# Performance work log

Hardware: AMD Instinct MI355X
Metric: run time of the kernel (lower is better)

The kernel has to match this reference:

```python
import math
import jax, jax.numpy as jnp
from jax import lax
import numpy as np

D_MODEL = 2048
BATCH = 1
SEQ = 8192
DEPTH = 2
DEC_BATCH = 16
DEC_SEQ = 2048

PLE_DIM = 256
GRID_W = 64
QBLK = 128
N_BRANCH = 4
H_A = 4
DK_A = 64
DV_A = 128
H_B = 4
Q_RANK_B = 512
KV_RANK_B = 512
DN_B = 128
DR_B = 64
DV_B = 128
H_C = 4
KV_C = 2
DH_C = 128
H_D = 4
DH_D = 128
DILATIONS = ((128, 1), (512, 4), (2048, 16))
N_DIL = 3
BRANCH_W = 512
D_FF = 4 * D_MODEL
N_BUCKETS = 32
REL_MAX_DIST = 1024
N_BIAS_HEADS = H_A + N_DIL * H_D
ROPE_THETA = 10000.0
NORM_EPS = 1e-6
NEG_INF = -1e30
IN_SIZES = (H_A * 2 * DK_A, H_A * 2 * DK_A, H_A * DV_A,
            Q_RANK_B, KV_RANK_B, DR_B,
            H_C * DH_C, KV_C * DH_C, KV_C * DH_C,
            N_DIL * H_D * DH_D, H_D * DH_D, H_D * DH_D)
IN_SPLITS = tuple(int(s) for s in np.cumsum(IN_SIZES)[:-1])
IN_WIDTH = int(sum(IN_SIZES))


def rms_norm(x, g):
    xf = x.astype(jnp.float32)
    y = xf * lax.rsqrt(jnp.mean(xf * xf, axis=-1, keepdims=True) + NORM_EPS)
    return (y * g).astype(x.dtype)


def rel_bucket(rel):
    half = N_BUCKETS // 2
    exact = half // 2
    n = jnp.abs(rel)
    nf = jnp.maximum(n, 1).astype(jnp.float32)
    large = exact + (jnp.log(nf / exact) / math.log(REL_MAX_DIST / exact) * (half - exact)).astype(jnp.int32)
    large = jnp.minimum(large, half - 1)
    return jnp.where(rel > 0, half, 0) + jnp.where(n < exact, n, large)


def rope(x, pos):
    d = x.shape[-1]
    half = d // 2
    inv = jnp.power(ROPE_THETA, -2.0 * jnp.arange(half, dtype=jnp.float32) / d)
    ang = pos[:, None] * inv[None, :]
    cos = jnp.cos(ang)[:, None, :]
    sin = jnp.sin(ang)[:, None, :]
    x1 = x[..., :half].astype(jnp.float32)
    x2 = x[..., half:].astype(jnp.float32)
    return jnp.concatenate([x1 * cos - x2 * sin, x2 * cos + x1 * sin], axis=-1).astype(x.dtype)


def axial_rope(x, row, col):
    half = x.shape[-1] // 2
    return jnp.concatenate([rope(x[..., :half], row), rope(x[..., half:], col)], axis=-1)


def dense_attention(q, k, v, bias_tbl, scale):
    B, S, Hk, G, dk = q.shape
    T = k.shape[1]
    nb = S // QBLK
    qb = q.reshape(B, nb, QBLK, Hk, G, dk).transpose(1, 0, 2, 3, 4, 5)
    kpos = jnp.arange(T, dtype=jnp.int32)

    def one(args):
        qblk, idx = args
        s = jnp.einsum('bqhgd,bkhd->bhgqk', qblk, k, preferred_element_type=jnp.float32) * scale
        if bias_tbl is not None:
            qpos = idx * QBLK + jnp.arange(QBLK, dtype=jnp.int32)
            bucket = rel_bucket(kpos[None, :] - qpos[:, None])
            s = s + bias_tbl[bucket].transpose(2, 3, 0, 1)
        p = jax.nn.softmax(s, axis=-1)
        return jnp.einsum('bhgqk,bkhd->bqhgd', p.astype(v.dtype), v)

    o = lax.map(one, (qb, jnp.arange(nb, dtype=jnp.int32)))
    return o.transpose(1, 0, 2, 3, 4, 5).reshape(B, S, Hk, G, v.shape[-1])


def dilated_band_attention(q, k, v, window, dil, bias_tbl, scale):
    B, S, H, d = q.shape
    half = window // (2 * dil)
    L = S // dil
    nb = -(-L // half)
    Lp = nb * half

    def to_sub(x):
        return x.reshape(B, L, dil, H, x.shape[-1]).transpose(0, 2, 1, 3, 4)

    qs = jnp.pad(to_sub(q), ((0, 0), (0, 0), (0, Lp - L), (0, 0), (0, 0))).reshape(B, dil, nb, half, H, d)

    def key_blocks(x):
        xp = jnp.pad(to_sub(x), ((0, 0), (0, 0), (half, Lp - L + half), (0, 0), (0, 0)))
        xb = xp.reshape(B, dil, nb + 2, half, H, x.shape[-1])
        return jnp.concatenate([xb[:, :, :-2], xb[:, :, 1:-1], xb[:, :, 2:]], axis=3)

    kb = key_blocks(k)
    vb = key_blocks(v)
    s = jnp.einsum('brnqhd,brnkhd->brnhqk', qs, kb, preferred_element_type=jnp.float32) * scale
    qi = jnp.arange(half, dtype=jnp.int32)[:, None]
    kj = jnp.arange(3 * half, dtype=jnp.int32)[None, :]
    rel = kj - half - qi
    bias = bias_tbl[rel_bucket(rel * dil)].transpose(2, 0, 1)
    kpos = (jnp.arange(nb, dtype=jnp.int32)[:, None] - 1) * half + kj
    valid = (kpos >= 0) & (kpos < L)
    mask = (jnp.abs(rel) <= half)[None] & valid[:, None, :]
    s = jnp.where(mask[:, None], s + bias, NEG_INF)
    lse = jax.nn.logsumexp(s, axis=-1)
    p = jnp.exp(s - lse[..., None])
    o = jnp.einsum('brnhqk,brnkhd->brnqhd', p.astype(v.dtype), vb)
    o = o.reshape(B, dil, Lp, H, d)[:, :, :L].transpose(0, 2, 1, 3, 4).reshape(B, S, H, d)
    lse = lse.transpose(0, 1, 2, 4, 3).reshape(B, dil, Lp, H)[:, :, :L].transpose(0, 2, 1, 3).reshape(B, S, H)
    return o, lse


def diff_attention(aq, ak, av, q_g, k_g, lq1, lk1, lq2, lk2, out_g, bias_tbl, lam_init):
    B, S, _ = aq.shape
    q = rms_norm(aq.reshape(B, S, H_A, 2, DK_A), q_g)
    k = rms_norm(ak.reshape(B, S, H_A, 2, DK_A), k_g)
    v = av.reshape(B, S, H_A, DV_A)
    tbl = bias_tbl[:, :, None]
    o1 = dense_attention(q[:, :, :, 0, None], k[:, :, :, 0], v, tbl, DK_A ** -0.5)
    o2 = dense_attention(q[:, :, :, 1, None], k[:, :, :, 1], v, tbl, DK_A ** -0.5)
    lam = (jnp.exp(jnp.sum(lq1.astype(jnp.float32) * lk1.astype(jnp.float32)))
           - jnp.exp(jnp.sum(lq2.astype(jnp.float32) * lk2.astype(jnp.float32))) + lam_init)
    o = (o1 - lam.astype(o1.dtype) * o2)[:, :, :, 0]
    o = rms_norm(o, out_g) * (1.0 - lam_init)
    return o.reshape(B, S, H_A * DV_A)


def latent_attention(cq, ckv, kr, cq_g, ckv_g, w_uq, w_ukv, q_g, k_g, pos):
    B, S, _ = cq.shape
    q = (rms_norm(cq, cq_g) @ w_uq).reshape(B, S, H_B, DN_B + DR_B)
    kv = (rms_norm(ckv, ckv_g) @ w_ukv).reshape(B, S, H_B, DN_B + DV_B)
    k_nope = kv[..., :DN_B]
    v = kv[..., DN_B:]
    k = jnp.concatenate([k_nope, jnp.broadcast_to(kr[:, :, None, :], (B, S, H_B, DR_B))], axis=-1)
    q = rms_norm(q, q_g)
    k = rms_norm(k, k_g)
    q = jnp.concatenate([q[..., :DN_B], rope(q[..., DN_B:], pos)], axis=-1)
    k = jnp.concatenate([k[..., :DN_B], rope(k[..., DN_B:], pos)], axis=-1)
    o = dense_attention(q[:, :, :, None], k, v, None, (DN_B + DR_B) ** -0.5)
    return o.reshape(B, S, H_B * DV_B)


def axial_gqa(cq, ck, cv, q_g, k_g, row, col):
    B, S, _ = cq.shape
    q = axial_rope(rms_norm(cq.reshape(B, S, H_C, DH_C), q_g), row, col)
    k = axial_rope(rms_norm(ck.reshape(B, S, KV_C, DH_C), k_g), row, col)
    v = cv.reshape(B, S, KV_C, DH_C)
    o = dense_attention(q.reshape(B, S, KV_C, H_C // KV_C, DH_C), k, v, None, DH_C ** -0.5)
    return o.reshape(B, S, H_C * DH_C)


def dilated_mixture(dq, dk, dv, q_g, k_g, bias_tbl):
    B, S, _ = dq.shape
    q = rms_norm(dq.reshape(B, S, N_DIL, H_D, DH_D), q_g)
    k = rms_norm(dk.reshape(B, S, H_D, DH_D), k_g)
    v = dv.reshape(B, S, H_D, DH_D)
    outs = []
    lses = []
    for g, (window, dil) in enumerate(DILATIONS):
        o, l = dilated_band_attention(q[:, :, g], k, v, window, dil,
                                      bias_tbl[:, g * H_D:(g + 1) * H_D], DH_D ** -0.5)
        outs.append(o)
        lses.append(l)
    w = jax.nn.softmax(jnp.stack(lses), axis=0)
    o = jnp.einsum('gbsh,gbshd->bshd', w.astype(v.dtype), jnp.stack(outs))
    return o.reshape(B, S, H_D * DH_D)


def setup_inputs(seed: int = 0) -> dict:
    key = jax.random.key(seed)
    ks = iter(jax.random.split(key, 40))
    f32 = jnp.float32

    def nrm(shape, scale):
        return jax.random.normal(next(ks), shape, f32) * scale

    def gain(shape):
        return 1.0 + 0.1 * jax.random.normal(next(ks), shape, f32)

    return {
        'x_prompt': nrm((BATCH, SEQ, D_MODEL), 1.0),
        'x_sample': nrm((DEC_BATCH, DEC_SEQ, D_MODEL), 1.0),
        'p_prompt': nrm((DEPTH, BATCH, SEQ, PLE_DIM), 1.0),
        'p_sample': nrm((DEPTH, DEC_BATCH, DEC_SEQ, PLE_DIM), 1.0),
        'rel_bias': nrm((N_BUCKETS, N_BIAS_HEADS), 0.5),
        'norm_mix': gain((DEPTH, D_MODEL)),
        'w_in': nrm((DEPTH, D_MODEL, IN_WIDTH), D_MODEL ** -0.5),
        'a_q_norm': gain((DEPTH, DK_A)),
        'a_k_norm': gain((DEPTH, DK_A)),
        'a_lambda_q1': nrm((DEPTH, DK_A), 0.1),
        'a_lambda_k1': nrm((DEPTH, DK_A), 0.1),
        'a_lambda_q2': nrm((DEPTH, DK_A), 0.1),
        'a_lambda_k2': nrm((DEPTH, DK_A), 0.1),
        'a_out_norm': gain((DEPTH, DV_A)),
        'b_cq_norm': gain((DEPTH, Q_RANK_B)),
        'b_ckv_norm': gain((DEPTH, KV_RANK_B)),
        'b_w_uq': nrm((DEPTH, Q_RANK_B, H_B * (DN_B + DR_B)), Q_RANK_B ** -0.5),
        'b_w_ukv': nrm((DEPTH, KV_RANK_B, H_B * (DN_B + DV_B)), KV_RANK_B ** -0.5),
        'b_q_norm': gain((DEPTH, DN_B + DR_B)),
        'b_k_norm': gain((DEPTH, DN_B + DR_B)),
        'c_q_norm': gain((DEPTH, DH_C)),
        'c_k_norm': gain((DEPTH, DH_C)),
        'd_q_norm': gain((DEPTH, DH_D)),
        'd_k_norm': gain((DEPTH, DH_D)),
        'w_gate': nrm((DEPTH, N_BRANCH, D_MODEL, D_MODEL), D_MODEL ** -0.5),
        'w_branch': nrm((DEPTH, N_BRANCH, BRANCH_W, D_MODEL), BRANCH_W ** -0.5),
        'w_out': nrm((DEPTH, D_MODEL, D_MODEL), D_MODEL ** -0.5),
        'norm_ffn': gain((DEPTH, D_MODEL)),
        'w_ff1': nrm((DEPTH, D_MODEL, D_FF), D_MODEL ** -0.5),
        'w_ff2': nrm((DEPTH, D_FF, D_MODEL), D_FF ** -0.5),
        'norm_ple': gain((DEPTH, D_MODEL)),
        'w_ple_gate': nrm((DEPTH, D_MODEL, D_MODEL), D_MODEL ** -0.5),
        'w_ple_proj': nrm((DEPTH, PLE_DIM, D_MODEL), PLE_DIM ** -0.5),
    }


def reference(x_prompt, x_sample, p_prompt, p_sample, rel_bias, norm_mix, w_in,
# ... rest of the reference not shown
```

## Files before the change

### kernel.hip

```cpp
#include <hip/hip_runtime.h>
#include <hip/hip_cooperative_groups.h>
#include <cstdio>
#include <cstdint>
namespace cg = cooperative_groups;

#ifndef COOP
#define COOP 1
#endif
#ifndef ATTN_V2
#define ATTN_V2 1
#endif

#define LAS __attribute__((address_space(3)))
typedef unsigned short bf16_t;
typedef short bf16x8 __attribute__((ext_vector_type(8)));
typedef float f32x4 __attribute__((ext_vector_type(4)));
typedef float f32x16 __attribute__((ext_vector_type(16)));
typedef unsigned u32x4 __attribute__((ext_vector_type(4)));
typedef unsigned u32x2 __attribute__((ext_vector_type(2)));
typedef float f32x4u __attribute__((ext_vector_type(4), aligned(4)));

constexpr int DM = 2048, TALL = 40960, TP = 8192, SS = 2048;
constexpr int NP = 5120;
constexpr int TCM = 24576;
constexpr int NVT = 1280;
constexpr int DFF = 8192;
constexpr int PC_AQ = 0, PC_AK = 512, PC_BCQ = 1024, PC_BCKV = 1536, PC_CQ = 2048, PC_CK = 2560, PC_DQ = 2816, PC_DK = 4352, PC_BKR = 4864;
constexpr float LOG2E = 1.4426950408889634f;
constexpr float EPS = 1e-6f;
constexpr int TABA_N = 16384, TABA_OFF = 8192, TABD_N = 2304, TABD_OFF = 1152;

constexpr size_t MiB = 1u << 20;
constexpr size_t WS_CTL = 0;
constexpr size_t WS_TABA = 64 * 1024;
constexpr size_t WS_TABD = 384 * 1024;
constexpr size_t WS_W = 1 * MiB;
constexpr size_t WO_IN = 0;
constexpr size_t WO_INV = WO_IN + (size_t)NP * 2048 * 2;
constexpr size_t WO_G = WO_INV + (size_t)NVT * 2048 * 2;
constexpr size_t WO_B = WO_G + (size_t)8192 * 2048 * 2;
constexpr size_t WO_O = WO_B + (size_t)8192 * 512 * 2;
constexpr size_t WO_1 = WO_O + (size_t)2048 * 2048 * 2;
constexpr size_t WO_2 = WO_1 + (size_t)8192 * 2048 * 2;
constexpr size_t WO_PG = WO_2 + (size_t)2048 * 8192 * 2;
constexpr size_t WO_PP = WO_PG + (size_t)2048 * 2048 * 2;
constexpr size_t WO_UQ = WO_PP + (size_t)2048 * 256 * 2;
constexpr size_t WO_UKN = WO_UQ + (size_t)768 * 512 * 2;
constexpr size_t WO_UKV = WO_UKN + (size_t)512 * 512 * 2;
constexpr size_t WO_END = WO_UKV + (size_t)512 * 512 * 2;
static_assert(WO_END <= 148 * MiB, "weights");
constexpr size_t WS_H = WS_W + 148 * MiB;
constexpr size_t WS_R1 = WS_H + (size_t)TCM * 2048 * 2;
constexpr size_t R1_PROJ = 0;
constexpr size_t R1_VT = R1_PROJ + (size_t)TCM * NP * 2;
constexpr size_t R1_QB = R1_VT + (size_t)NVT * TCM * 2;
constexpr size_t R1_KB = R1_QB + (size_t)TCM * 768 * 2;
constexpr size_t R1_VTB = R1_KB + (size_t)TCM * 768 * 2;
constexpr size_t R1_END = R1_VTB + (size_t)512 * TCM * 2;
static_assert(R1_END >= (size_t)TCM * 8192 * 2, "Y / FFH overlay");
constexpr size_t WS_R2 = WS_R1 + R1_END;
constexpr size_t WS_R3 = WS_R2 + (size_t)TCM * 2048 * 4;
constexpr size_t WS_END = WS_R3 + (size_t)TCM * 2048 * 2;

constexpr int LDS_BYTES = 147456;

typedef float f32x2_t __attribute__((ext_vector_type(2))); typedef __bf16 bf16x2_t __attribute__((ext_vector_type(2)));
__device__ __forceinline__ unsigned cvt_pk_bf16(float lo, float hi) { f32x2_t v = {lo, hi}; bf16x2_t b = __builtin_convertvector(v, bf16x2_t); return __builtin_bit_cast(unsigned, b); }
__device__ __forceinline__ float bf_lo(unsigned u) { return __uint_as_float(u << 16); }
// ... 1 lines not shown
__device__ __forceinline__ float wave_sum(float v) {
#pragma unroll
    for (int o = 1; o < 64; o <<= 1) v += __shfl_xor(v, o);
    return v;
}
__device__ __forceinline__ float sigmoidf_fast(float x) { return __builtin_amdgcn_rcpf(1.0f + __builtin_amdgcn_exp2f(-x * LOG2E)); }
__device__ __forceinline__ const float* xrow_ptr(const float* s0, const float* s1, int m) { return m < TP ? s0 + (size_t)m * DM : s1 + (size_t)(m - TP) * DM; }

namespace pg8 {
constexpr int BM = 256, BK = 64, HALF = 128, HTB = HALF * BK * 2, STAGE_BYTES = 8 * HTB, NXCD = 8, WGM = 8;
__host__ __device__ __forceinline__ int lds_byte(int r, int c) { const int st = (r >> 4) * 2 + (c >> 5), rr = r & 15, cc = c & 31, ob = rr * 64 + cc * 2; return st * 1024 + (ob ^ (((ob >> 9) & 1) << 5)); }
__host__ __device__ __forceinline__ void stage_rc(int b, int& R, int& C) { const int st = b / 1024, sb = b % 1024, swz = sb ^ (((sb >> 9) & 1) << 5); R = (st >> 1) * 16 + swz / 64; C = (st & 1) * 32 + (swz % 64) / 2; }
__host__ __device__ __forceinline__ int perm32(int rho) { const int n = rho >> 4, i = rho & 15; return 8 * (i >> 2) + 4 * n + (i & 3); }

struct Unit { int pm, pn; long aoff; };
struct Gemm { const bf16_t* A; const bf16_t* Bt; int lda, ldb, K; };

struct Order {
    int nM, nN, nwg, G, c, rep, adiv; long astep;
    __device__ void init(int nM_, int nN_, int G_, int c_, int rep_, int adiv_, long astep_) { nM = nM_; nN = nN_; nwg = nM * nN; G = G_; c = c_; rep = rep_; adiv = adiv_; astep = astep_; }
    __device__ bool next(int i, Unit& u) const {
        const int t = i / rep, sub = i - t * rep;
        const long L = (long)t * G + c; if (L >= nwg) return false;
        int wgid = (int)L; { const int q = nwg / NXCD, r = nwg % NXCD, xcd = wgid % NXCD, off = wgid / NXCD; wgid = (xcd < r ? xcd * (q + 1) : r * (q + 1) + (xcd - r) * q) + off; }
        const int nig = WGM * nN, gid = wgid / nig, fm = gid * WGM, gsz = (nM - fm) < WGM ? (nM - fm) : WGM;
        u.pm = fm + ((wgid % nig) % gsz); const int pn = (wgid % nig) / gsz; u.pn = pn + sub * nN; u.aoff = (long)(pn / adiv) * astep; return true;
    }
};

enum { EK_BF16 = 0, EK_SPLIT192 = 1, EK_RELU2 = 2, EK_GATE = 3, EK_RES = 4, EK_PLE = 5 };
struct Epi {
    static constexpr bool PERM = true;
    int kind; bf16_t* O; long ldc; const bf16_t* Y; float* part; const float* xs0; const float* xs1; float* xout; int m0;
    __device__ __forceinline__ void operator()(const f32x4 (&acc)[2][2][4][2], const Unit& u, int wr, int wc, int fr, int fq) const {
        const int row0 = u.pm * BM + wr * 64 + fr, col0 = u.pn * BM + wc * 32 + 8 * fq;
        if (kind <= EK_RELU2) {
#pragma unroll
            for (int ai = 0; ai < 2; ++ai)
#pragma unroll
                for (int m = 0; m < 4; ++m) { const int row = row0 + ai * HALF + m * 16;
#pragma unroll
                    for (int bj = 0; bj < 2; ++bj) { int col = col0 + bj * HALF; f32x4 v0 = acc[ai][bj][m][0], v1 = acc[ai][bj][m][1];
                        if (kind == EK_RELU2) {
#pragma unroll
                            for (int e = 0; e < 4; ++e) { float a = fmaxf(v0[e], 0.f), b = fmaxf(v1[e], 0.f); v0[e] = a * a; v1[e] = b * b; } }
                        if (kind == EK_SPLIT192) col = (col >> 7) * 192 + (col & 127);
                        u32x4 w; w.x = cvt_pk_bf16(v0[0], v0[1]); w.y = cvt_pk_bf16(v0[2], v0[3]); w.z = cvt_pk_bf16(v1[0], v1[1]); w.w = cvt_pk_bf16(v1[2], v1[3]);
                        *(u32x4*)(O + (size_t)row * ldc + col) = w; } }
        } else if (kind == EK_GATE) {
            const int oc = u.pn * 64 + wc * 16 + 4 * fq;
#pragma unroll
            for (int ai = 0; ai < 2; ++ai)
#pragma unroll
                for (int m = 0; m < 4; ++m) { const int row = row0 + ai * HALF + m * 16;
                    const bf16_t* yp = Y + (size_t)row * 8192 + oc;
                    f32x4 r = (f32x4){0.f, 0.f, 0.f, 0.f};
#pragma unroll
                    for (int b = 0; b < 4; ++b) { const u32x2 y = *(const u32x2*)(yp + b * 2048); const f32x4 v = acc[ai][b >> 1][m][b & 1];
                        r[0] += sigmoidf_fast(v[0]) * bf_lo(y.x); r[1] += sigmoidf_fast(v[1]) * bf_hi(y.x); r[2] += sigmoidf_fast(v[2]) * bf_lo(y.y); r[3] += sigmoidf_fast(v[3]) * bf_hi(y.y); }
                    u32x2 w; w.x = cvt_pk_bf16(r[0], r[1]); w.y = cvt_pk_bf16(r[2], r[3]);
                    *(u32x2*)(O + (size_t)row * 2048 + oc) = w; }
        } else {
#pragma unroll
            for (int ai = 0; ai < 2; ++ai)
#pragma unroll
                for (int m = 0; m < 4; ++m) { const int row = row0 + ai * HALF + m * 16; const int gm = m0 + row;
                    const float* xs = xrow_ptr(xs0, xs1, gm); float* xo = xout + (size_t)gm * DM;
#pragma unroll
                    for (int bj = 0; bj < 2; ++bj) { const int col = col0 + bj * HALF; f32x4 v0 = acc[ai][bj][m][0], v1 = acc[ai][bj][m][1];
                        const f32x4 x0 = *(const f32x4*)(xs + col), x1 = *(const f32x4*)(xs + col + 4);
                        if (kind == EK_PLE) { const u32x4 y = *(const u32x4*)(Y + (size_t)row * 2048 + col);
                            v0[0] = sigmoidf_fast(v0[0]) * bf_lo(y.x); v0[1] = sigmoidf_fast(v0[1]) * bf_hi(y.x); v0[2] = sigmoidf_fast(v0[2]) * bf_lo(y.y); v0[3] = sigmoidf_fast(v0[3]) * bf_hi(y.y);
                            v1[0] = sigmoidf_fast(v1[0]) * bf_lo(y.z); v1[1] = sigmoidf_fast(v1[1]) * bf_hi(y.z); v1[2] = sigmoidf_fast(v1[2]) * bf_lo(y.w); v1[3] = sigmoidf_fast(v1[3]) * bf_hi(y.w); }
                        *(f32x4*)(xo + col) = x0 + v0; *(f32x4*)(xo + col + 4) = x1 + v1; } }
        }
    }
};

template <bool ALIGN_EPI = true>
__device__ __forceinline__ void gemm_phase(LAS unsigned char* lds, const Gemm g, const Order& S, const Epi& E, const int tid) {
    const int wid = __builtin_amdgcn_readfirstlane(tid >> 6), lane = tid & 63, wr = wid >> 2, wc = wid & 3, fr = lane & 15, fq = lane >> 4;
    const int K = g.K, nt = K / BK;
    unsigned voffA[2], voffB[2];
#pragma unroll
    for (int i = 0; i < 2; ++i) { int R, C; stage_rc(tid * 16 + i * 8192, R, C); const int Rb = Epi::PERM ? ((R & ~31) + perm32(R & 31)) : R;
        voffA[i] = (unsigned)(R * g.lda + C) * 2u; voffB[i] = (unsigned)(Rb * g.ldb + C) * 2u; }
    const size_t kstep = (size_t)(BK * 2);
    const size_t hstA = (size_t)HALF * g.lda * 2, hstB = (size_t)HALF * g.ldb * 2;
    const size_t tstA = 2 * hstA, tstB = 2 * hstB;
    const unsigned ldsw = (unsigned)wid * 1024u;
    const int aoff = lds_byte(wr * 64 + fr, fq * 8), boff = lds_byte(wc * 32 + fr, fq * 8);
#define PG8_SA(b, h) (((b) * 2 + (h)) * HTB)
#define PG8_SB(b, h) ((4 + (b) * 2 + (h)) * HTB)
#define PG8_STAGE(bufoff, gbase, voff) do { _Pragma("unroll") for (int _i = 0; _i < 2; ++_i) \
        __builtin_amdgcn_global_load_lds((const unsigned*)((const char*)(gbase) + (voff)[_i]), (LAS unsigned*)(lds + (bufoff) + ldsw + _i * 8192), 16, 0, 0); } while (0)
#define PG8_LDA(dst, b, h) do { _Pragma("unroll") for (int m = 0; m < 4; ++m) _Pragma("unroll") for (int k = 0; k < 2; ++k) dst[m][k] = *(const LAS bf16x8*)(lds + PG8_SA(b, h) + aoff + m * 2048 + k * 1024); } while (0)
#define PG8_LDB(dst, b, h) do { _Pragma("unroll") for (int n = 0; n < 2; ++n) _Pragma("unroll") for (int k = 0; k < 2; ++k) dst[n][k] = *(const LAS bf16x8*)(lds + PG8_SB(b, h) + boff + n * 2048 + k * 1024); } while (0)
#define PG8_MMA(ai, bj, At, Bt) do { __builtin_amdgcn_s_setprio(1); _Pragma("unroll") for (int m = 0; m < 4; ++m) _Pragma("unroll") for (int n = 0; n < 2; ++n) _Pragma("unroll") for (int k = 0; k < 2; ++k) \
        acc[ai][bj][m][n] = __builtin_amdgcn_mfma_f32_16x16x32_bf16(Bt[n][k], At[m][k], acc[ai][bj][m][n], 0, 0, 0); __builtin_amdgcn_s_setprio(0); } while (0)
#define PG8_WAIT_V(n) asm volatile("s_waitcnt vmcnt(" #n ")" ::: "memory")
#define PG8_WAIT_L(n) asm volatile("s_waitcnt lgkmcnt(" #n ")" ::: "memory")
#define PG8_BAR __builtin_amdgcn_s_barrier()
#define PG8_SCHED __builtin_amdgcn_sched_barrier(0)
    Unit cur, nxt; int ui = 0;
    if (!S.next(0, cur)) return;
    f32x4 acc[2][2][4][2];
#pragma unroll
// ... 45 lines not shown
    PG8_WAIT_V(0);
    if constexpr (!ALIGN_EPI) { if (wr == 0) PG8_BAR; }
    PG8_BAR;
#undef PG8_SA
#undef PG8_SB
#undef PG8_STAGE
#undef PG8_LDA
#undef PG8_LDB
#undef PG8_MMA
#undef PG8_WAIT_V
#undef PG8_WAIT_L
#undef PG8_BAR
#undef PG8_SCHED
}
}

struct Args { const float* in[33]; float* out; unsigned char* ws; int ph_lo, ph_hi; };
enum { I_XP = 0, I_XS, I_PP, I_PS, I_RELB, I_NMIX, I_WIN, I_AQN, I_AKN, I_ALQ1, I_ALK1, I_ALQ2, I_ALK2, I_AON, I_BCQN, I_BCKVN, I_BWUQ, I_BWUKV, I_BQN, I_BKN,
       I_CQN, I_CKN, I_DQN, I_DKN, I_WG, I_WB, I_WO, I_NFFN, I_W1, I_W2, I_NPLE, I_WPG, I_WPP };

__device__ __forceinline__ int rel_bucket(int rel) {
    const int n = rel < 0 ? -rel : rel;
    const float nf = (float)(n > 1 ? n : 1);
    int large = 8 + (int)(logf(nf / 8.0f) / 4.852030263919617f * 8.0f);
    large = large < 15 ? large : 15;
    return (rel > 0 ? 16 : 0) + (n < 8 ? n : large);
}
__device__ __forceinline__ void build_tables(const float* relb, float* tabA, float* tabD, int gtid, int gthreads) {
    for (int i = gtid; i < 4 * TABA_N; i += gthreads) { const int h = i / TABA_N, d = i % TABA_N - TABA_OFF; tabA[i] = relb[rel_bucket(d) * 16 + h] * LOG2E; }
    for (int i = gtid; i < 12 * TABD_N; i += gthreads) { const int gh = i / TABD_N, d = i % TABD_N - TABD_OFF; const int g = gh >> 2; const int dil = g == 0 ? 1 : (g == 1 ? 4 : 16);
        const int ad = d < 0 ? -d : d; const bool ok = (ad % dil == 0) && (ad <= 64 * dil);
        tabD[i] = ok ? relb[rel_bucket(d) * 16 + 4 + gh] * LOG2E : -1e30f; }
}
__device__ __forceinline__ void transpose_item(const float* W, int N, int k0, int n0, bf16_t* dst, int K, LAS float* scr, int lane, int gate_b = -1) {
#pragma unroll 8
    for (int i = 0; i < 32; ++i) { const int kk = 2 * i + (lane >> 5); scr[kk * 33 + (lane & 31)] = W[(size_t)(k0 + kk) * N + n0 + (lane & 31)]; }
    asm volatile("s_waitcnt lgkmcnt(0)" ::: "memory");
    const int c = lane & 7;
#pragma unroll
    for (int j = 0; j < 4; ++j) { const int n = (lane >> 3) + 8 * j; const LAS float* s = scr + (8 * c) * 33 + n;
        u32x4 o; o.x = cvt_pk_bf16(s[0 * 33], s[1 * 33]); o.y = cvt_pk_bf16(s[2 * 33], s[3 * 33]); o.z = cvt_pk_bf16(s[4 * 33], s[5 * 33]); o.w = cvt_pk_bf16(s[6 * 33], s[7 * 33]);
        size_t drow = (size_t)n;
        if (gate_b >= 0) { const int nn = n0 + n, j = nn & 63; drow = (size_t)((nn >> 6) * 256 + 128 * (gate_b >> 1) + 32 * (j >> 4) + 8 * ((j >> 2) & 3) + 4 * (gate_b & 1) + (j & 3)); }
        *(u32x4*)(dst + drow * K + k0 + 8 * c) = o; }
    asm volatile("s_waitcnt lgkmcnt(0)" ::: "memory");
}
__device__ __forceinline__ int win_row(int n0) {
    if (n0 < 512) return PC_AQ + n0;
    if (n0 < 1024) return PC_AK + (n0 - 512);
    if (n0 < 1536) return -(0 + (n0 - 1024) + 1);
    if (n0 < 2048) return PC_BCQ + (n0 - 1536);
    if (n0 < 2560) return PC_BCKV + (n0 - 2048);
    if (n0 < 2624) return PC_BKR + (n0 - 2560);
    if (n0 < 3136) return PC_CQ + (n0 - 2624);
    if (n0 < 3392) return PC_CK + (n0 - 3136);
    if (n0 < 3648) return -(512 + (n0 - 3392) + 1);
    if (n0 < 5184) return PC_DQ + (n0 - 3648);
    if (n0 < 5696) return PC_DK + (n0 - 5184);
    return -(768 + (n0 - 5696) + 1);
}
__device__ __forceinline__ void convert_weights(const Args& a, int layer, unsigned char* W, LAS float* scr, int gw, int ngw, int lane) {
    constexpr int I_IN = 32 * 194, I_G = 4 * 32 * 64, I_B = 4 * 8 * 64, I_O = 32 * 64, I_1 = 32 * 256, I_2 = 128 * 64, I_PG = 32 * 64, I_PPn = 4 * 64, I_UQ = 8 * 24, I_UKV = 8 * 32;
    constexpr int NIT = I_IN + I_G + I_B + I_O + I_1 + I_2 + I_PG + I_PPn + I_UQ + I_UKV;
    for (int it = gw; it < NIT; it += ngw) {
        int r = it;
        if (r < I_IN) { const int kb = r / 194, nb = r % 194; const int dr = win_row(nb * 32);
            bf16_t* dst = dr >= 0 ? (bf16_t*)(W + WO_IN) + (size_t)dr * 2048 : (bf16_t*)(W + WO_INV) + (size_t)(-dr - 1) * 2048;
            transpose_item(a.in[I_WIN] + (size_t)layer * 2048 * 6208, 6208, kb * 64, nb * 32, dst, 2048, scr, lane); continue; } r -= I_IN;
        if (r < I_G) { const int b = r / 2048, q = r % 2048, kb = q / 64, nb = q % 64;
            transpose_item(a.in[I_WG] + ((size_t)layer * 4 + b) * 2048 * 2048, 2048, kb * 64, nb * 32, (bf16_t*)(W + WO_G), 2048, scr, lane, b); continue; } r -= I_G;
        if (r < I_B) { const int b = r / 512, q = r % 512, kb = q / 64, nb = q % 64;
            transpose_item(a.in[I_WB] + ((size_t)layer * 4 + b) * 512 * 2048, 2048, kb * 64, nb * 32, (bf16_t*)(W + WO_B) + ((size_t)b * 2048 + nb * 32) * 512, 512, scr, lane); continue; } r -= I_B;
        if (r < I_O) { const int kb = r / 64, nb = r % 64;
            transpose_item(a.in[I_WO] + (size_t)layer * 2048 * 2048, 2048, kb * 64, nb * 32, (bf16_t*)(W + WO_O) + (size_t)(nb * 32) * 2048, 2048, scr, lane); continue; } r -= I_O;
        if (r < I_1) { const int kb = r / 256, nb = r % 256;
            transpose_item(a.in[I_W1] + (size_t)layer * 2048 * 8192, 8192, kb * 64, nb * 32, (bf16_t*)(W + WO_1) + (size_t)(nb * 32) * 2048, 2048, scr, lane); continue; } r -= I_1;
        if (r < I_2) { const int kb = r / 64, nb = r % 64;
            transpose_item(a.in[I_W2] + (size_t)layer * 8192 * 2048, 2048, kb * 64, nb * 32, (bf16_t*)(W + WO_2) + (size_t)(nb * 32) * 8192, 8192, scr, lane); continue; } r -= I_2;
        if (r < I_PG) { const int kb = r / 64, nb = r % 64;
            transpose_item(a.in[I_WPG] + (size_t)layer * 2048 * 2048, 2048, kb * 64, nb * 32, (bf16_t*)(W + WO_PG) + (size_t)(nb * 32) * 2048, 2048, scr, lane); continue; } r -= I_PG;
        if (r < I_PPn) { const int kb = r / 64, nb = r % 64;
            transpose_item(a.in[I_WPP] + (size_t)layer * 256 * 2048, 2048, kb * 64, nb * 32, (bf16_t*)(W + WO_PP) + (size_t)(nb * 32) * 256, 256, scr, lane); continue; } r -= I_PPn;
        if (r < I_UQ) { const int kb = r / 24, nb = r % 24;
            transpose_item(a.in[I_BWUQ] + (size_t)layer * 512 * 768, 768, kb * 64, nb * 32, (bf16_t*)(W + WO_UQ) + (size_t)(nb * 32) * 512, 512, scr, lane); continue; } r -= I_UQ;
        { const int kb = r / 32, nb = r % 32; const int n0 = nb * 32, h = n0 >> 8, j0 = n0 & 255;
            bf16_t* dst = j0 < 128 ? (bf16_t*)(W + WO_UKN) + (size_t)(h * 128 + j0) * 512 : (bf16_t*)(W + WO_UKV) + (size_t)(h * 128 + j0 - 128) * 512;
            transpose_item(a.in[I_BWUKV] + (size_t)layer * 512 * 1024, 1024, kb * 64, n0, dst, 512, scr, lane); }
    }
}

__device__ __forceinline__ void norm_row(const float* x, const float* g, bf16_t* out, int lane) {
    f32x4 v[8]; float s = 0.f;
#pragma unroll
    for (int j = 0; j < 8; ++j) { v[j] = *(const f32x4*)(x + 4 * lane + 256 * j); s += (v[j][0] * v[j][0] + v[j][1] * v[j][1]) + (v[j][2] * v[j][2] + v[j][3] * v[j][3]); }
    const float rs = 1.0f / sqrtf(wave_sum(s) * (1.0f / 2048.0f) + EPS);
#pragma unroll
    for (int j = 0; j < 8; ++j) { const f32x4 gg = *(const f32x4*)(g + 4 * lane + 256 * j);
        u32x2 w; w.x = cvt_pk_bf16(v[j][0] * rs * gg[0], v[j][1] * rs * gg[1]); w.y = cvt_pk_bf16(v[j][2] * rs * gg[2], v[j][3] * rs * gg[3]);
        *(u32x2*)(out + 4 * lane + 256 * j) = w; }
}
__device__ __forceinline__ void load8(const bf16_t* p, float (&f)[8]) { const u32x4 v = *(const u32x4*)p; f[0] = bf_lo(v.x); f[1] = bf_hi(v.x); f[2] = bf_lo(v.y); f[3] = bf_hi(v.y); f[4] = bf_lo(v.z); f[5] = bf_hi(v.z); f[6] = bf_lo(v.w); f[7] = bf_hi(v.w); }
__device__ __forceinline__ void store8(bf16_t* p, const float (&f)[8]) { u32x4 w; w.x = cvt_pk_bf16(f[0], f[1]); w.y = cvt_pk_bf16(f[2], f[3]); w.z = cvt_pk_bf16(f[4], f[5]); w.w = cvt_pk_bf16(f[6], f[7]); *(u32x4*)p = w; }
template <int GRP> __device__ __forceinline__ void norm8(float (&f)[8], const float* g, float scale, int lane) {
    float s = 0.f;
#pragma unroll
    for (int e = 0; e < 8; ++e) s += f[e] * f[e];
#pragma unroll
    for (int o = 1; o < GRP; o <<= 1) s += __shfl_xor(s, o);
    const float rs = scale / sqrtf(s * (1.0f / (GRP * 8)) + EPS);
    const int gi = (lane & (GRP - 1)) * 8;
#pragma unroll
    for (int e = 0; e < 8; ++e) f[e] = f[e] * rs * g[gi + e];
}
// ... 458 lines not shown
        const unsigned gen = old / nloc;
        if (old + 1u == (gen + 1u) * nloc) {
            __builtin_amdgcn_fence(__ATOMIC_RELEASE, "agent");
            asm volatile("s_waitcnt vmcnt(0)" ::: "memory");
            const unsigned og = xb_add(&bar[XB_TOP], 1u);
            const unsigned tg = og / nx;
            if (og + 1u == (tg + 1u) * nx) xb_add(&bar[XB_TOPGEN], 1u);
            else XB_SPIN(xb_ld(&bar[XB_TOPGEN]) == tg, bar);
            __builtin_amdgcn_fence(__ATOMIC_ACQUIRE, "agent");
            xb_add(&bar[XB_XGEN(b.x)], 1u);
            asm volatile("s_waitcnt vmcnt(0)" ::: "memory");
        } else {
            XB_SPIN(xb_ld(&bar[XB_XGEN(b.x)]) == gen, bar);
            __builtin_amdgcn_fence(__ATOMIC_ACQUIRE, "agent");
            asm volatile("s_waitcnt vmcnt(0)" ::: "memory");
        }
    }
    __syncthreads();
}

__global__ void __launch_bounds__(512, 2) mega(Args a) {
    extern __shared__ __attribute__((aligned(16))) unsigned char lds_raw[];
    LAS unsigned char* lds = (LAS unsigned char*)lds_raw;
    const int G = gridDim.x, bx = blockIdx.x;
    unsigned char* ws = a.ws;
    unsigned* ctl = (unsigned*)(ws + WS_CTL);
    float* tabA = (float*)(ws + WS_TABA); float* tabD = (float*)(ws + WS_TABD);
    unsigned char* W = ws + WS_W;
    bf16_t* H = (bf16_t*)(ws + WS_H);
    bf16_t* PROJ = (bf16_t*)(ws + WS_R1 + R1_PROJ); bf16_t* VT = (bf16_t*)(ws + WS_R1 + R1_VT); bf16_t* QB = (bf16_t*)(ws + WS_R1 + R1_QB);
    bf16_t* KB = (bf16_t*)(ws + WS_R1 + R1_KB); bf16_t* VTB = (bf16_t*)(ws + WS_R1 + R1_VTB);
    bf16_t* Y = (bf16_t*)(ws + WS_R1); bf16_t* FFH = (bf16_t*)(ws + WS_R1);
    bf16_t* BR = (bf16_t*)(ws + WS_R2); float* PART = (float*)(ws + WS_R2); bf16_t* U = (bf16_t*)(ws + WS_R2);
    bf16_t* MERGED = (bf16_t*)(ws + WS_R3); bf16_t* P16 = (bf16_t*)(ws + WS_R3);
    cg::grid_group grid = cg::this_grid();
    volatile LAS unsigned* bst = (volatile LAS unsigned*)(lds + 131072 + 64);
    if (threadIdx.x < 2) bst[threadIdx.x] = 0u;
    __syncthreads();
    XcdBarrier xbar = xcd_barrier_post(ctl + 1024, bst);

    for (int pid = a.ph_lo; pid < a.ph_hi; ++pid) {
        int tid = threadIdx.x; asm volatile("" : "+v"(tid));
        const int lane = tid & 63, wave = __builtin_amdgcn_readfirstlane(tid >> 6);
        const int gw = bx * 8 + wave, ngw = G * 8;
        const int layer = pid / 31, q = pid % 31;
        if (q == 0) {
            if (layer == 0) build_tables(a.in[I_RELB], tabA, tabD, bx * 512 + tid, G * 512);
#ifndef NO_CONV
            convert_weights(a, layer, W, (LAS float*)(lds + wave * 16384), gw, ngw, lane);
#endif
        } else {
            const int chunk = (q - 1) / 15, k = (q - 1) % 15 + 1;
            const int m0 = chunk == 0 ? 0 : 16384, TC = chunk == 0 ? 16384 : 24576, nMt = TC / 256;
            const float* xs0 = layer == 0 ? a.in[I_XP] : a.out; const float* xs1 = layer == 0 ? a.in[I_XS] : a.out + (size_t)TP * DM;
#ifdef NO_ROWS
            if (0) {
#else
            if (k == 1 || k == 10 || k == 13) {
#endif
                if (k == 1 || k == 10) { if (k == 10) { xs0 = a.out; xs1 = a.out + (size_t)TP * DM; }
                    const float* g = (k == 1 ? a.in[I_NMIX] : a.in[I_NFFN]) + layer * DM;
                    for (int r = gw; r < TC; r += ngw) norm_row(xrow_ptr(xs0, xs1, m0 + r), g, H + (size_t)r * DM, lane);
                } else {
                    const float* g = a.in[I_NPLE] + layer * DM;
                    for (int r = gw; r < TC; r += ngw) { const int m = m0 + r; norm_row(a.out + (size_t)m * DM, g, H + (size_t)r * DM, lane);
                        const float* pr = m < TP ? a.in[I_PP] + ((size_t)layer * TP + m) * 256 : a.in[I_PS] + ((size_t)layer * 32768 + (m - TP)) * 256;
                        const f32x4 v = *(const f32x4*)(pr + 4 * lane); u32x2 w; w.x = cvt_pk_bf16(v[0], v[1]); w.y = cvt_pk_bf16(v[2], v[3]); *(u32x2*)(P16 + (size_t)r * 256 + 4 * lane) = w; }
                }
#ifdef NO_ROWS
            } else if (0) {
#else
            } else if (k == 3 || k == 5) {
#endif
                for (int r = gw; r < TC; r += ngw) { const int m = m0 + r; const int tseq = m < TP ? m : (m - TP) % SS;
                    if (k == 3) post1_row(a, layer, PROJ + (size_t)r * NP, tseq, lane);
                    else post2_row(a, layer, QB + (size_t)r * 768, KB + (size_t)r * 768, PROJ + (size_t)r * NP, tseq, lane); }
            } else if (k == 6) {
                AttnBufs B{PROJ, VT, QB, KB, VTB, BR, tabA, tabD};
#ifndef NO_ATTN
                #if ATTN_V2
                attn2_phase(a, B, layer, chunk, ctl + 64 * (layer * 2 + chunk), tid, lane, wave, lds);
#else
                attn_phase(a, B, layer, chunk, ctl + 64 * (layer * 2 + chunk), lane, (LAS float*)(lds + wave * 16384));
#endif
#endif
            } else {
                const int njobs = (k == 2) ? 2 : (k == 4 ? 3 : 1);
                int coff = 0;
                for (int j = 0; j < njobs; ++j) {
                    pg8::Gemm g; pg8::Epi E; int nM = nMt, nN = 8, rep = 1, adiv = 1 << 30; long astep = 0;
                    E.kind = pg8::EK_BF16; E.O = nullptr; E.ldc = 0; E.Y = nullptr; E.part = nullptr; E.xs0 = xs0; E.xs1 = xs1; E.xout = a.out; E.m0 = m0;
                    g.A = H; g.Bt = (const bf16_t*)(W + WO_IN); g.lda = 2048; g.ldb = 2048; g.K = 2048;
                    if (k == 2 && j == 0) { nN = NP / 256; E.O = PROJ; E.ldc = NP; }
                    else if (k == 2) { g.A = (const bf16_t*)(W + WO_INV); g.Bt = H; nM = NVT / 256; nN = nMt; E.O = VT; E.ldc = TCM; }
                    else if (k == 4 && j == 0) { g.A = PROJ + PC_BCQ; g.lda = NP; g.Bt = (const bf16_t*)(W + WO_UQ); g.ldb = 512; g.K = 512; nN = 3; E.O = QB; E.ldc = 768; }
                    else if (k == 4 && j == 1) { g.A = PROJ + PC_BCKV; g.lda = NP; g.Bt = (const bf16_t*)(W + WO_UKN); g.ldb = 512; g.K = 512; nN = 2; E.kind = pg8::EK_SPLIT192; E.O = KB; E.ldc = 768; }
                    else if (k == 4) { g.A = (const bf16_t*)(W + WO_UKV); g.lda = 512; g.Bt = PROJ + PC_BCKV; g.ldb = NP; g.K = 512; nM = 2; nN = nMt; E.O = VTB; E.ldc = TCM; }
                    else if (k == 7) { g.A = BR; g.Bt = (const bf16_t*)(W + WO_B); g.ldb = 512; g.K = 512; nN = 32; adiv = 8; astep = 1024; E.O = Y; E.ldc = 8192; }
                    else if (k == 8) { g.Bt = (const bf16_t*)(W + WO_G); nN = 32; E.kind = pg8::EK_GATE; E.O = MERGED; E.Y = Y; }
                    else if (k == 9) { g.A = MERGED; g.Bt = (const bf16_t*)(W + WO_O); E.kind = pg8::EK_RES; }
                    else if (k == 11) { g.Bt = (const bf16_t*)(W + WO_1); nN = 32; E.kind = pg8::EK_RELU2; E.O = FFH; E.ldc = 8192; }
                    else if (k == 12) { g.A = FFH; g.lda = 8192; g.Bt = (const bf16_t*)(W + WO_2); g.ldb = 8192; g.K = 8192; E.kind = pg8::EK_RES; E.xs0 = a.out; E.xs1 = a.out + (size_t)TP * DM; }
                    else if (k == 14) { g.A = P16; g.lda = 256; g.Bt = (const bf16_t*)(W + WO_PP); g.ldb = 256; g.K = 256; E.O = U; E.ldc = 2048; }
                    else { g.Bt = (const bf16_t*)(W + WO_PG); E.kind = pg8::EK_PLE; E.Y = U; E.xs0 = a.out; E.xs1 = a.out + (size_t)TP * DM; }
                    pg8::Order S; S.init(nM, nN, G, (bx + G - coff) % G, rep, adiv, astep);
#ifndef NO_GEMM
                    pg8::gemm_phase<true>(lds, g, S, E, tid);
#endif
                    coff = (coff + (nM * nN) % G) % G;
                }
            }
        }
        if (pid + 1 < a.ph_hi) { if (pid == a.ph_lo) grid.sync(); else xcd_barrier(xbar); }
    }
}

extern "C" void kernel_launch(void* const* d_in, const int* in_sizes, int n_in, void* d_out, int out_size, void* d_ws, size_t ws_size, hipStream_t stream) {
    static int grid = 0;
    if (grid == 0) {
        if (n_in != 33 || out_size != TALL * DM || ws_size < WS_END) { fprintf(stderr, "kernel_launch: unexpected shapes (n_in %d out %d ws %zu need %zu)\n", n_in, out_size, ws_size, (size_t)WS_END); grid = -1; return; }
        int dev = 0, cus = 0, per_cu = 0;
        hipGetDevice(&dev); hipDeviceGetAttribute(&cus, hipDeviceAttributeMultiprocessorCount, dev);
        if (hipFuncSetAttribute((const void*)mega, hipFuncAttributeMaxDynamicSharedMemorySize, LDS_BYTES) != hipSuccess) { fprintf(stderr, "kernel_launch: hipFuncSetAttribute failed\n"); grid = -1; return; }
        if (hipOccupancyMaxActiveBlocksPerMultiprocessor(&per_cu, (const void*)mega, 512, LDS_BYTES) != hipSuccess || per_cu < 1) per_cu = 1;
        (void)hipGetLastError();
        grid = cus * per_cu;
        if (grid <= 0) grid = 256;
    }
    if (grid < 0) return;
    hipMemsetAsync((char*)d_ws + WS_CTL, 0, 32768, stream);
    Args a{};
    for (int i = 0; i < 33; ++i) a.in[i] = (const float*)d_in[i];
    a.out = (float*)d_out; a.ws = (unsigned char*)d_ws;
    constexpr int NPH = 62;
#if COOP
    a.ph_lo = 0; a.ph_hi = NPH;
    void* args[] = {&a};
    hipError_t e = hipLaunchCooperativeKernel((const void*)mega, dim3(grid), dim3(512), args, LDS_BYTES, stream);
    if (e != hipSuccess) fprintf(stderr, "cooperative launch failed: %s (grid %d)\n", hipGetErrorString(e), grid);
#else
    for (int p = 0; p < NPH; ++p) { a.ph_lo = p; a.ph_hi = p + 1; hipLaunchKernelGGL(mega, dim3(grid), dim3(512), LDS_BYTES, stream, a); }
#endif
}
```

Baseline: 16.71 ms.

## Fuse FFN and PLE RMSNorms into residual GEMM epilogues, dropping norm phases

The residual-add epilogues of the output-projection and FF2 GEMMs now also write a bf16 copy of the new residual and atomically accumulate per-row sums of squares. The RMSNorm gain vectors are folded into the FF1 and PLE-gate weights during conversion. The per-row rsqrt scale is applied in the FF1 and PLE epilogues, and the PLE projection GEMM is co-scheduled with FF1. This removes three standalone row-normalization phases per layer-chunk (62 down to 50 phases and grid barriers). The cost is extra epilogue stores and atomics, and the GEMMs now consume an unnormalized bf16 residual, which changes rounding.

```diff
diff --git a/kernel.hip b/kernel.hip
--- a/kernel.hip
+++ b/kernel.hip
@@ -34,6 +34,7 @@
 constexpr size_t WS_CTL = 0;
 constexpr size_t WS_TABA = 64 * 1024;
 constexpr size_t WS_TABD = 384 * 1024;
+constexpr size_t WS_SS = 512 * 1024;
 constexpr size_t WS_W = 1 * MiB;
 constexpr size_t WO_IN = 0;
 constexpr size_t WO_INV = WO_IN + (size_t)NP * 2048 * 2;
@@ -101,6 +102,7 @@
 struct Epi {
     static constexpr bool PERM = true;
     int kind; bf16_t* O; long ldc; const bf16_t* Y; float* part; const float* xs0; const float* xs1; float* xout; int m0;
+    bf16_t* Hout; float* ssq; const float* rsq;
     __device__ __forceinline__ void operator()(const f32x4 (&acc)[2][2][4][2], const Unit& u, int wr, int wc, int fr, int fq) const {
         const int row0 = u.pm * BM + wr * 64 + fr, col0 = u.pn * BM + wc * 32 + 8 * fq;
         if (kind <= EK_RELU2) {
@@ -108,11 +110,12 @@
             for (int ai = 0; ai < 2; ++ai)
 #pragma unroll
                 for (int m = 0; m < 4; ++m) { const int row = row0 + ai * HALF + m * 16;
+                    float rs = 1.f; if (kind == EK_RELU2) rs = 1.0f / sqrtf(rsq[row] * (1.0f / 2048.0f) + EPS);
 #pragma unroll
                     for (int bj = 0; bj < 2; ++bj) { int col = col0 + bj * HALF; f32x4 v0 = acc[ai][bj][m][0], v1 = acc[ai][bj][m][1];
                         if (kind == EK_RELU2) {
 #pragma unroll
-                            for (int e = 0; e < 4; ++e) { float a = fmaxf(v0[e], 0.f), b = fmaxf(v1[e], 0.f); v0[e] = a * a; v1[e] = b * b; } }
+                            for (int e = 0; e < 4; ++e) { float a = fmaxf(v0[e], 0.f) * rs, b = fmaxf(v1[e], 0.f) * rs; v0[e] = a * a; v1[e] = b * b; } }
                         if (kind == EK_SPLIT192) col = (col >> 7) * 192 + (col & 127);
                         u32x4 w; w.x = cvt_pk_bf16(v0[0], v0[1]); w.y = cvt_pk_bf16(v0[2], v0[3]); w.z = cvt_pk_bf16(v1[0], v1[1]); w.w = cvt_pk_bf16(v1[2], v1[3]);
                         *(u32x4*)(O + (size_t)row * ldc + col) = w; } }
@@ -135,13 +138,19 @@
 #pragma unroll
                 for (int m = 0; m < 4; ++m) { const int row = row0 + ai * HALF + m * 16; const int gm = m0 + row;
                     const float* xs = xrow_ptr(xs0, xs1, gm); float* xo = xout + (size_t)gm * DM;
+                    float rs = 1.f, sq = 0.f; if (kind == EK_PLE) rs = 1.0f / sqrtf(rsq[row] * (1.0f / 2048.0f) + EPS);
 #pragma unroll
                     for (int bj = 0; bj < 2; ++bj) { const int col = col0 + bj * HALF; f32x4 v0 = acc[ai][bj][m][0], v1 = acc[ai][bj][m][1];
                         const f32x4 x0 = *(const f32x4*)(xs + col), x1 = *(const f32x4*)(xs + col + 4);
-                        if (kind == EK_PLE) { const u32x4 y = *(const u32x4*)(Y + (size_t)row * 2048 + col);
+                        if (kind == EK_PLE) { const u32x4 y = *(const u32x4*)(Y + (size_t)row * 2048 + col); v0 = v0 * rs; v1 = v1 * rs;
                             v0[0] = sigmoidf_fast(v0[0]) * bf_lo(y.x); v0[1] = sigmoidf_fast(v0[1]) * bf_hi(y.x); v0[2] = sigmoidf_fast(v0[2]) * bf_lo(y.y); v0[3] = sigmoidf_fast(v0[3]) * bf_hi(y.y);
                             v1[0] = sigmoidf_fast(v1[0]) * bf_lo(y.z); v1[1] = sigmoidf_fast(v1[1]) * bf_hi(y.z); v1[2] = sigmoidf_fast(v1[2]) * bf_lo(y.w); v1[3] = sigmoidf_fast(v1[3]) * bf_hi(y.w); }
-                        *(f32x4*)(xo + col) = x0 + v0; *(f32x4*)(xo + col + 4) = x1 + v1; } }
+                        const f32x4 n0 = x0 + v0, n1 = x1 + v1;
+                        *(f32x4*)(xo + col) = n0; *(f32x4*)(xo + col + 4) = n1;
+                        if (Hout) { u32x4 w; w.x = cvt_pk_bf16(n0[0], n0[1]); w.y = cvt_pk_bf16(n0[2], n0[3]); w.z = cvt_pk_bf16(n1[0], n1[1]); w.w = cvt_pk_bf16(n1[2], n1[3]);
+                            *(u32x4*)(Hout + (size_t)row * DM + col) = w;
+                            sq += (n0[0] * n0[0] + n0[1] * n0[1]) + (n0[2] * n0[2] + n0[3] * n0[3]) + (n1[0] * n1[0] + n1[1] * n1[1]) + (n1[2] * n1[2] + n1[3] * n1[3]); } }
+                    if (Hout) { sq += __shfl_xor(sq, 16); sq += __shfl_xor(sq, 32); if (fq == 0) atomicAdd(ssq + row, sq); } }
         }
     }
 };
@@ -253,9 +262,9 @@
         const int ad = d < 0 ? -d : d; const bool ok = (ad % dil == 0) && (ad <= 64 * dil);
         tabD[i] = ok ? relb[rel_bucket(d) * 16 + 4 + gh] * LOG2E : -1e30f; }
 }
-__device__ __forceinline__ void transpose_item(const float* W, int N, int k0, int n0, bf16_t* dst, int K, LAS float* scr, int lane, int gate_b = -1) {
+__device__ __forceinline__ void transpose_item(const float* W, int N, int k0, int n0, bf16_t* dst, int K, LAS float* scr, int lane, int gate_b = -1, const float* gsc = nullptr) {
 #pragma unroll 8
-    for (int i = 0; i < 32; ++i) { const int kk = 2 * i + (lane >> 5); scr[kk * 33 + (lane & 31)] = W[(size_t)(k0 + kk) * N + n0 + (lane & 31)]; }
+    for (int i = 0; i < 32; ++i) { const int kk = 2 * i + (lane >> 5); float w = W[(size_t)(k0 + kk) * N + n0 + (lane & 31)]; if (gsc) w *= gsc[k0 + kk]; scr[kk * 33 + (lane & 31)] = w; }
     asm volatile("s_waitcnt lgkmcnt(0)" ::: "memory");
     const int c = lane & 7;
 #pragma unroll
@@ -295,11 +304,11 @@
         if (r < I_O) { const int kb = r / 64, nb = r % 64;
             transpose_item(a.in[I_WO] + (size_t)layer * 2048 * 2048, 2048, kb * 64, nb * 32, (bf16_t*)(W + WO_O) + (size_t)(nb * 32) * 2048, 2048, scr, lane); continue; } r -= I_O;
         if (r < I_1) { const int kb = r / 256, nb = r % 256;
-            transpose_item(a.in[I_W1] + (size_t)layer * 2048 * 8192, 8192, kb * 64, nb * 32, (bf16_t*)(W + WO_1) + (size_t)(nb * 32) * 2048, 2048, scr, lane); continue; } r -= I_1;
+            transpose_item(a.in[I_W1] + (size_t)layer * 2048 * 8192, 8192, kb * 64, nb * 32, (bf16_t*)(W + WO_1) + (size_t)(nb * 32) * 2048, 2048, scr, lane, -1, a.in[I_NFFN] + layer * DM); continue; } r -= I_1;
         if (r < I_2) { const int kb = r / 64, nb = r % 64;
             transpose_item(a.in[I_W2] + (size_t)layer * 8192 * 2048, 2048, kb * 64, nb * 32, (bf16_t*)(W + WO_2) + (size_t)(nb * 32) * 8192, 8192, scr, lane); continue; } r -= I_2;
         if (r < I_PG) { const int kb = r / 64, nb = r % 64;
-            transpose_item(a.in[I_WPG] + (size_t)layer * 2048 * 2048, 2048, kb * 64, nb * 32, (bf16_t*)(W + WO_PG) + (size_t)(nb * 32) * 2048, 2048, scr, lane); continue; } r -= I_PG;
+            transpose_item(a.in[I_WPG] + (size_t)layer * 2048 * 2048, 2048, kb * 64, nb * 32, (bf16_t*)(W + WO_PG) + (size_t)(nb * 32) * 2048, 2048, scr, lane, -1, a.in[I_NPLE] + layer * DM); continue; } r -= I_PG;
         if (r < I_PPn) { const int kb = r / 64, nb = r % 64;
             transpose_item(a.in[I_WPP] + (size_t)layer * 256 * 2048, 2048, kb * 64, nb * 32, (bf16_t*)(W + WO_PP) + (size_t)(nb * 32) * 256, 256, scr, lane); continue; } r -= I_PPn;
         if (r < I_UQ) { const int kb = r / 24, nb = r % 24;
@@ -824,7 +833,8 @@
     bf16_t* KB = (bf16_t*)(ws + WS_R1 + R1_KB); bf16_t* VTB = (bf16_t*)(ws + WS_R1 + R1_VTB);
     bf16_t* Y = (bf16_t*)(ws + WS_R1); bf16_t* FFH = (bf16_t*)(ws + WS_R1);
     bf16_t* BR = (bf16_t*)(ws + WS_R2); float* PART = (float*)(ws + WS_R2); bf16_t* U = (bf16_t*)(ws + WS_R2);
-    bf16_t* MERGED = (bf16_t*)(ws + WS_R3); bf16_t* P16 = (bf16_t*)(ws + WS_R3);
+    bf16_t* MERGED = (bf16_t*)(ws + WS_R3); bf16_t* P16 = (bf16_t*)(ws + WS_R2 + 100 * MiB);
+    float* ssA = (float*)(ws + WS_SS); float* ssB = ssA + TCM;
     cg::grid_group grid = cg::this_grid();
     volatile LAS unsigned* bst = (volatile LAS unsigned*)(lds + 131072 + 64);
     if (threadIdx.x < 2) bst[threadIdx.x] = 0u;
@@ -835,30 +845,26 @@
         int tid = threadIdx.x; asm volatile("" : "+v"(tid));
         const int lane = tid & 63, wave = __builtin_amdgcn_readfirstlane(tid >> 6);
         const int gw = bx * 8 + wave, ngw = G * 8;
-        const int layer = pid / 31, q = pid % 31;
+        const int layer = pid / 25, q = pid % 25;
         if (q == 0) {
             if (layer == 0) build_tables(a.in[I_RELB], tabA, tabD, bx * 512 + tid, G * 512);
 #ifndef NO_CONV
             convert_weights(a, layer, W, (LAS float*)(lds + wave * 16384), gw, ngw, lane);
 #endif
         } else {
-            const int chunk = (q - 1) / 15, k = (q - 1) % 15 + 1;
+            const int chunk = (q - 1) / 12, kidx = (q - 1) % 12; const int k = kidx < 9 ? kidx + 1 : (kidx == 9 ? 11 : (kidx == 10 ? 12 : 15));
             const int m0 = chunk == 0 ? 0 : 16384, TC = chunk == 0 ? 16384 : 24576, nMt = TC / 256;
             const float* xs0 = layer == 0 ? a.in[I_XP] : a.out; const float* xs1 = layer == 0 ? a.in[I_XS] : a.out + (size_t)TP * DM;
 #ifdef NO_ROWS
             if (0) {
 #else
-            if (k == 1 || k == 10 || k == 13) {
-#endif
-                if (k == 1 || k == 10) { if (k == 10) { xs0 = a.out; xs1 = a.out + (size_t)TP * DM; }
-                    const float* g = (k == 1 ? a.in[I_NMIX] : a.in[I_NFFN]) + layer * DM;
-                    for (int r = gw; r < TC; r += ngw) norm_row(xrow_ptr(xs0, xs1, m0 + r), g, H + (size_t)r * DM, lane);
-                } else {
-                    const float* g = a.in[I_NPLE] + layer * DM;
-                    for (int r = gw; r < TC; r += ngw) { const int m = m0 + r; norm_row(a.out + (size_t)m * DM, g, H + (size_t)r * DM, lane);
-                        const float* pr = m < TP ? a.in[I_PP] + ((size_t)layer * TP + m) * 256 : a.in[I_PS] + ((size_t)layer * 32768 + (m - TP)) * 256;
-                        const f32x4 v = *(const f32x4*)(pr + 4 * lane); u32x2 w; w.x = cvt_pk_bf16(v[0], v[1]); w.y = cvt_pk_bf16(v[2], v[3]); *(u32x2*)(P16 + (size_t)r * 256 + 4 * lane) = w; }
-                }
+            if (k == 1) {
+#endif
+                const float* g = a.in[I_NMIX] + layer * DM;
+                for (int r = gw; r < TC; r += ngw) { const int m = m0 + r; norm_row(xrow_ptr(xs0, xs1, m), g, H + (size_t)r * DM, lane);
+                    const float* pr = m < TP ? a.in[I_PP] + ((size_t)layer * TP + m) * 256 : a.in[I_PS] + ((size_t)layer * 32768 + (m - TP)) * 256;
+                    const f32x4 v = *(const f32x4*)(pr + 4 * lane); u32x2 w; w.x = cvt_pk_bf16(v[0], v[1]); w.y = cvt_pk_bf16(v[2], v[3]); *(u32x2*)(P16 + (size_t)r * 256 + 4 * lane) = w;
+                    if (lane == 0) { ssA[r] = 0.f; ssB[r] = 0.f; } }
 #ifdef NO_ROWS
             } else if (0) {
 #else
@@ -877,11 +883,11 @@
 #endif
 #endif
             } else {
-                const int njobs = (k == 2) ? 2 : (k == 4 ? 3 : 1);
+                const int njobs = (k == 2 || k == 11) ? 2 : (k == 4 ? 3 : 1);
                 int coff = 0;
                 for (int j = 0; j < njobs; ++j) {
                     pg8::Gemm g; pg8::Epi E; int nM = nMt, nN = 8, rep = 1, adiv = 1 << 30; long astep = 0;
-                    E.kind = pg8::EK_BF16; E.O = nullptr; E.ldc = 0; E.Y = nullptr; E.part = nullptr; E.xs0 = xs0; E.xs1 = xs1; E.xout = a.out; E.m0 = m0;
+                    E.kind = pg8::EK_BF16; E.O = nullptr; E.ldc = 0; E.Y = nullptr; E.part = nullptr; E.xs0 = xs0; E.xs1 = xs1; E.xout = a.out; E.m0 = m0; E.Hout = nullptr; E.ssq = nullptr; E.rsq = nullptr;
                     g.A = H; g.Bt = (const bf16_t*)(W + WO_IN); g.lda = 2048; g.ldb = 2048; g.K = 2048;
                     if (k == 2 && j == 0) { nN = NP / 256; E.O = PROJ; E.ldc = NP; }
                     else if (k == 2) { g.A = (const bf16_t*)(W + WO_INV); g.Bt = H; nM = NVT / 256; nN = nMt; E.O = VT; E.ldc = TCM; }
@@ -890,11 +896,11 @@
                     else if (k == 4) { g.A = (const bf16_t*)(W + WO_UKV); g.lda = 512; g.Bt = PROJ + PC_BCKV; g.ldb = NP; g.K = 512; nM = 2; nN = nMt; E.O = VTB; E.ldc = TCM; }
                     else if (k == 7) { g.A = BR; g.Bt = (const bf16_t*)(W + WO_B); g.ldb = 512; g.K = 512; nN = 32; adiv = 8; astep = 1024; E.O = Y; E.ldc = 8192; }
                     else if (k == 8) { g.Bt = (const bf16_t*)(W + WO_G); nN = 32; E.kind = pg8::EK_GATE; E.O = MERGED; E.Y = Y; }
-                    else if (k == 9) { g.A = MERGED; g.Bt = (const bf16_t*)(W + WO_O); E.kind = pg8::EK_RES; }
-                    else if (k == 11) { g.Bt = (const bf16_t*)(W + WO_1); nN = 32; E.kind = pg8::EK_RELU2; E.O = FFH; E.ldc = 8192; }
-                    else if (k == 12) { g.A = FFH; g.lda = 8192; g.Bt = (const bf16_t*)(W + WO_2); g.ldb = 8192; g.K = 8192; E.kind = pg8::EK_RES; E.xs0 = a.out; E.xs1 = a.out + (size_t)TP * DM; }
-                    else if (k == 14) { g.A = P16; g.lda = 256; g.Bt = (const bf16_t*)(W + WO_PP); g.ldb = 256; g.K = 256; E.O = U; E.ldc = 2048; }
-                    else { g.Bt = (const bf16_t*)(W + WO_PG); E.kind = pg8::EK_PLE; E.Y = U; E.xs0 = a.out; E.xs1 = a.out + (size_t)TP * DM; }
+                    else if (k == 9) { g.A = MERGED; g.Bt = (const bf16_t*)(W + WO_O); E.kind = pg8::EK_RES; E.Hout = H; E.ssq = ssA; }
+                    else if (k == 11 && j == 0) { g.Bt = (const bf16_t*)(W + WO_1); nN = 32; E.kind = pg8::EK_RELU2; E.O = FFH; E.ldc = 8192; E.rsq = ssA; }
+                    else if (k == 11) { g.A = P16; g.lda = 256; g.Bt = (const bf16_t*)(W + WO_PP); g.ldb = 256; g.K = 256; E.O = U; E.ldc = 2048; }
+                    else if (k == 12) { g.A = FFH; g.lda = 8192; g.Bt = (const bf16_t*)(W + WO_2); g.ldb = 8192; g.K = 8192; E.kind = pg8::EK_RES; E.xs0 = a.out; E.xs1 = a.out + (size_t)TP * DM; E.Hout = H; E.ssq = ssB; }
+                    else { g.Bt = (const bf16_t*)(W + WO_PG); E.kind = pg8::EK_PLE; E.Y = U; E.xs0 = a.out; E.xs1 = a.out + (size_t)TP * DM; E.rsq = ssB; }
                     pg8::Order S; S.init(nM, nN, G, (bx + G - coff) % G, rep, adiv, astep);
 #ifndef NO_GEMM
                     pg8::gemm_phase<true>(lds, g, S, E, tid);
@@ -924,7 +930,7 @@
     Args a{};
     for (int i = 0; i < 33; ++i) a.in[i] = (const float*)d_in[i];
     a.out = (float*)d_out; a.ws = (unsigned char*)d_ws;
-    constexpr int NPH = 62;
+    constexpr int NPH = 50;
 #if COOP
     a.ph_lo = 0; a.ph_hi = NPH;
     void* args[] = {&a};
```

New measurement: 16.56 ms. Within noise of the previous version (-0.9%).
